# Performance work log

Measured on AMD Instinct MI355X. Metric: run time of the kernel, lower is better.

Reference implementation:

```python
"""Two-layer interleaved hybrid decoder trunk: FoX forgetting attention (layer 0) and RetNet multi-scale retention (layer 1).

Each layer is a single pre-RMSNorm mixer sub-layer: one combined input projection whose columns are
partitioned into the layer's main causal mixer heads, 4 memory cross-attention heads and a SiLU gate
path spanning the whole mixing width. The head-group outputs are concatenated, multiplied by SiLU(gate),
and sent through one output projection, then added to the residual stream. A final RMSNorm closes the trunk.

Inputs:  x (BATCH, SEQ, D_MODEL), mem (BATCH, N_MEM, D_MODEL), plus parameters.
Output:  (BATCH, SEQ, D_MODEL)
"""
import math
import jax, jax.numpy as jnp
from jax import lax
import numpy as np

D_MODEL = 1024
BATCH = 8
SEQ = 2048
DEPTH = 2

N_MIXERS = 2
HEAD_DIM = 128
N_MAIN_HEADS = 12
N_MEM_HEADS = 4
N_MEM = 256
INNER = (N_MAIN_HEADS + N_MEM_HEADS) * HEAD_DIM
MAIN_W = N_MAIN_HEADS * HEAD_DIM
MEM_W = N_MEM_HEADS * HEAD_DIM
RET_KEY_DIM = HEAD_DIM // 2
BLOCK_Q = 128
RET_CHUNK = 128
ROPE_BASE = 10000.0
EPS = 1e-6
NEG = -1e30
FOX_IN = 3 * MAIN_W + N_MAIN_HEADS + MEM_W + INNER
RET_IN = 2 * N_MAIN_HEADS * RET_KEY_DIM + MAIN_W + MEM_W + INNER
N_FOX = len(range(0, DEPTH, N_MIXERS))
N_RET = len(range(1, DEPTH, N_MIXERS))


def rmsnorm(x, g):
    xf = x.astype(jnp.float32)
    y = xf * lax.rsqrt(jnp.mean(xf * xf, axis=-1, keepdims=True) + EPS)
    return (y * g.astype(jnp.float32)).astype(x.dtype)


def split_cols(t, sizes):
    idx = list(np.cumsum(sizes)[:-1])
    return jnp.split(t, idx, axis=-1)


def rotary(t, pos):
    half = t.shape[-1] // 2
    inv = 1.0 / (ROPE_BASE ** (jnp.arange(half, dtype=jnp.float32) / half))
    ang = pos[:, None] * inv[None, :]
    cos = jnp.cos(ang)[None, :, None, :].astype(t.dtype)
    sin = jnp.sin(ang)[None, :, None, :].astype(t.dtype)
    t1, t2 = t[..., :half], t[..., half:]
    return jnp.concatenate([t1 * cos - t2 * sin, t1 * sin + t2 * cos], axis=-1)


def fox_attention(q, k, v, f_logit, b_f):
    B, S, _ = q.shape
    H, d = N_MAIN_HEADS, HEAD_DIM
    q = q.reshape(B, S, H, d).transpose(0, 2, 1, 3)
    k = k.reshape(B, S, H, d).transpose(0, 2, 1, 3)
    v = v.reshape(B, S, H, d).transpose(0, 2, 1, 3)
    log_f = jax.nn.log_sigmoid(f_logit.astype(jnp.float32) + b_f.astype(jnp.float32))
    c = jnp.cumsum(log_f, axis=1).transpose(0, 2, 1)
    nb = S // BLOCK_Q
    qb = q.reshape(B, H, nb, BLOCK_Q, d).transpose(2, 0, 1, 3, 4)
    cb = c.reshape(B, H, nb, BLOCK_Q).transpose(2, 0, 1, 3)
    starts = jnp.arange(nb, dtype=jnp.int32) * BLOCK_Q
    key_pos = jnp.arange(S, dtype=jnp.int32)
    scale = 1.0 / math.sqrt(d)

    def block(args):
        qi, ci, st = args
        qpos = st + jnp.arange(BLOCK_Q, dtype=jnp.int32)
        s = jnp.einsum('bhqd,bhkd->bhqk', qi, k).astype(jnp.float32) * scale
        s = s + ci[..., None] - c[:, :, None, :]
        mask = key_pos[None, :] <= qpos[:, None]
        s = jnp.where(mask[None, None], s, NEG)
        p = jax.nn.softmax(s, axis=-1).astype(v.dtype)
        return jnp.einsum('bhqk,bhkd->bhqd', p, v)

    out = lax.map(block, (qb, cb, starts))
    return out.transpose(1, 0, 3, 2, 4).reshape(B, S, H * d)


def retention(q, k, v):
    B, S, _ = q.shape
    H, dk, dv, C = N_MAIN_HEADS, RET_KEY_DIM, HEAD_DIM, RET_CHUNK
    pos = jnp.arange(S, dtype=jnp.float32)
    qf = rotary(q.reshape(B, S, H, dk).astype(jnp.float32), pos)
    kf = rotary(k.reshape(B, S, H, dk).astype(jnp.float32), pos) * (dk ** -0.5)
    vf = v.reshape(B, S, H, dv).astype(jnp.float32)
    lg = jnp.log1p(-jnp.exp2(-5.0 - jnp.arange(H, dtype=jnp.float32)))
    n = jnp.arange(C, dtype=jnp.float32)
    diff = n[:, None] - n[None, :]
    d_inner = jnp.where(diff[None] >= 0, jnp.exp(lg[:, None, None] * jnp.maximum(diff, 0.0)[None]), 0.0)
    xi = jnp.exp(lg[:, None] * (n[None, :] + 1.0))
    zeta = jnp.exp(lg[:, None] * (C - 1.0 - n[None, :]))
    g_chunk = jnp.exp(lg * C)
    nc = S // C

    def to_chunks(t):
        return t.reshape(B, nc, C, H, t.shape[-1]).transpose(1, 0, 3, 2, 4)

    def step(R, xs):
        qc, kc, vc = xs
        inner = jnp.einsum('bhnd,bhmd->bhnm', qc, kc) * d_inner[None]
        o = jnp.einsum('bhnm,bhme->bhne', inner, vc)
        o = o + jnp.einsum('bhnd,bhde->bhne', qc, R) * xi[None, :, :, None]
        R = g_chunk[None, :, None, None] * R + jnp.einsum('bhmd,bhme->bhde', kc * zeta[None, :, :, None], vc)
        return R, o

    R0 = jnp.zeros((B, H, dk, dv), jnp.float32)
    _, out = lax.scan(step, R0, (to_chunks(qf), to_chunks(kf), to_chunks(vf)))
    out = out.transpose(1, 0, 3, 2, 4).reshape(B, S, H, dv)
    out = out * lax.rsqrt(jnp.mean(out * out, axis=-1, keepdims=True) + EPS)
    return out.reshape(B, S, H * dv).astype(q.dtype)


def mem_cross_attention(q_mem, mem_n, w_kv):
    B, S, _ = q_mem.shape
    kv = mem_n @ w_kv
    km, vm = split_cols(kv, [MEM_W, MEM_W])
    q = q_mem.reshape(B, S, N_MEM_HEADS, HEAD_DIM)
    km = km.reshape(B, -1, N_MEM_HEADS, HEAD_DIM)
    vm = vm.reshape(B, -1, N_MEM_HEADS, HEAD_DIM)
    s = jnp.einsum('bshd,bmhd->bhsm', q, km).astype(jnp.float32) / math.sqrt(HEAD_DIM)
    p = jax.nn.softmax(s, axis=-1).astype(vm.dtype)
    return jnp.einsum('bhsm,bmhd->bshd', p, vm).reshape(B, S, MEM_W)


def setup_inputs(seed: int = 0) -> dict:
    key = jax.random.key(seed)
    ks = jax.random.split(key, 10)
    f32 = jnp.float32
    x = jax.random.normal(ks[0], (BATCH, SEQ, D_MODEL), f32)
    mem = jax.random.normal(ks[1], (BATCH, N_MEM, D_MODEL), f32)
    norm_g = 1.0 + 0.02 * jax.random.normal(ks[2], (DEPTH, D_MODEL), f32)
    fox_w_in = jax.random.normal(ks[3], (N_FOX, D_MODEL, FOX_IN), f32) * D_MODEL ** -0.5
    fox_b_f = 3.0 + 0.5 * jax.random.normal(ks[4], (N_FOX, N_MAIN_HEADS), f32)
    ret_w_in = jax.random.normal(ks[5], (N_RET, D_MODEL, RET_IN), f32) * D_MODEL ** -0.5
    mem_norm_g = 1.0 + 0.02 * jax.random.normal(ks[6], (D_MODEL,), f32)
    w_mem_kv = jax.random.normal(ks[7], (DEPTH, D_MODEL, 2 * MEM_W), f32) * D_MODEL ** -0.5
    w_out = jax.random.normal(ks[8], (DEPTH, INNER, D_MODEL), f32) * INNER ** -0.5
    final_norm_g = 1.0 + 0.02 * jax.random.normal(ks[9], (D_MODEL,), f32)
    return {"x": x, "mem": mem, "norm_g": norm_g, "fox_w_in": fox_w_in, "fox_b_f": fox_b_f,
            "ret_w_in": ret_w_in, "mem_norm_g": mem_norm_g, "w_mem_kv": w_mem_kv,
            "w_out": w_out, "final_norm_g": final_norm_g}


def reference(x, mem, norm_g, fox_w_in, fox_b_f, ret_w_in, mem_norm_g, w_mem_kv, w_out, final_norm_g):
    mem_n = rmsnorm(mem, mem_norm_g)
    for i in range(DEPTH):
        h = rmsnorm(x, norm_g[i])
        j = i // N_MIXERS
        if i % N_MIXERS == 0:
            proj = h @ fox_w_in[j]
            q, k, v, f_logit, q_mem, z = split_cols(
                proj, [MAIN_W, MAIN_W, MAIN_W, N_MAIN_HEADS, MEM_W, INNER])
            main = fox_attention(q, k, v, f_logit, fox_b_f[j])
        else:
            proj = h @ ret_w_in[j]
            qk_w = N_MAIN_HEADS * RET_KEY_DIM
            q, k, v, q_mem, z = split_cols(proj, [qk_w, qk_w, MAIN_W, MEM_W, INNER])
            main = retention(q, k, v)
        memo = mem_cross_attention(q_mem, mem_n, w_mem_kv[i])
        o = jnp.concatenate([main, memo], axis=-1) * jax.nn.silu(z)
        x = x + o @ w_out[i]
    return rmsnorm(x, final_norm_g)
```

## Files before the change

### kernel.hip

```cpp
#include <hip/hip_runtime.h>
#include <hip/hip_bf16.h>
#include <hip/hip_cooperative_groups.h>
#include <cstdio>
#include <cstdint>
namespace cg = cooperative_groups;

#ifndef MK_MULTI_LAUNCH
#define MK_MULTI_LAUNCH 0
#endif

constexpr int NB = 8, SEQ = 2048, DM = 1024, MROWS = NB * SEQ;
constexpr int NH = 12, NHM = 4, HD = 128, NMEM = 256;
constexpr int MAIN_W = NH * HD, MEM_W = NHM * HD, INNER = MAIN_W + MEM_W;
constexpr int FOX_IN = 3 * MAIN_W + NH + MEM_W + INNER;
constexpr int RET_IN = 2 * NH * 64 + MAIN_W + MEM_W + INNER;
constexpr int PITCH = 7168;
constexpr int NPROJ0 = 7168, NPROJ1 = 5632;
constexpr int L0_Q = 0, L0_K = 1536, L0_V = 3072, L0_QM = 4608, L0_Z = 5120;
constexpr int L1_Q = 0, L1_K = 768, L1_V = 1536, L1_QM = 3072, L1_Z = 3584, L1_H = 5632;
constexpr float EPS = 1e-6f;
constexpr float SQRT_HD = 11.313708498984761f;

constexpr size_t MiB = 1u << 20;
constexpr size_t WS_WIN = 0, WS_WKV = 14 * MiB, WS_WOUT = 16 * MiB, WS_PROJ = 20 * MiB, WS_MEMN = 244 * MiB, WS_KVM = 248 * MiB,
// ... 245 lines not shown
#pragma unroll
        for (int r = 0; r < 16; ++r) p1[r] = __builtin_amdgcn_exp2f(p1[r]);
        float ps = 0;
#pragma unroll
        for (int r = 0; r < 16; ++r) ps += p0[r];
#pragma unroll
        for (int r = 0; r < 16; ++r) ps += p1[r];
        { auto rr = __builtin_amdgcn_permlane32_swap(__float_as_uint(ps), __float_as_uint(ps), false, false);
          ps = __uint_as_float(rr[0]) + __uint_as_float(rr[1]); }
        l_reg = l_reg * alpha + ps;
    }
    PK4(p0, 0, pa0); PK4(p0, 8, pa1); PK4(p1, 0, pa2); PK4(p1, 8, pa3);
}
#undef PK4
template <int KB, int NQF>
__device__ __forceinline__ void qkt(f32x16& p0, f32x16& p1, const char* K_lds, int r32, int hi, const bf16x8* qr) {
    p0 = f32x16{}; p1 = f32x16{};
    const char* kb[4];
#pragma unroll
    for (int dd = 0; dd < 4; ++dd) kb[dd] = K_lds + KB * SHM_K + KSWZ(r32, (dd * 16 + hi * 8) * 2);
#pragma unroll
    for (int d0 = 0; d0 < NQF; ++d0) { const char* a = kb[d0 & 3] + (d0 >> 2) * 128;
        bf16x8 b0 = *reinterpret_cast<const bf16x8*>(a);
        bf16x8 b1 = *reinterpret_cast<const bf16x8*>(a + 32 * 256);
        p0 = __builtin_amdgcn_mfma_f32_32x32x16_bf16(b0, qr[d0], p0, 0, 0, 0);
        p1 = __builtin_amdgcn_mfma_f32_32x32x16_bf16(b1, qr[d0], p1, 0, 0, 0); }
}
template <int VB>
__device__ __forceinline__ void pv_tile(f32x16* o, int vb0, bf16x8 pa0, bf16x8 pa1, bf16x8 pa2, bf16x8 pa3) {
#define TRRD(dst, off) asm volatile("ds_read_b64_tr_b16 %0, %1 offset:%2" : "=&v"(dst) : "v"(vb0), "i"(off) : "memory")
#define PV_D0(d0) do { s16x4 l0, l1, l2, l3, h0, h1, h2, h3; constexpr int b_ = VB * SHM_V + v_rd_off(d0, 0, 0); \
        TRRD(l0, b_); TRRD(h0, b_ + 2048); TRRD(l1, b_ + 4096); TRRD(h1, b_ + 6144); TRRD(l2, b_ + 8192); TRRD(h2, b_ + 10240); TRRD(l3, b_ + 12288); TRRD(h3, b_ + 14336); \
        asm volatile("s_waitcnt lgkmcnt(0)" ::: "memory"); SBAR();   \
        o[d0] = __builtin_amdgcn_mfma_f32_32x32x16_bf16(pa0, (bf16x8){l0[0], l0[1], l0[2], l0[3], h0[0], h0[1], h0[2], h0[3]}, o[d0], 0, 0, 0);   \
        o[d0] = __builtin_amdgcn_mfma_f32_32x32x16_bf16(pa1, (bf16x8){l1[0], l1[1], l1[2], l1[3], h1[0], h1[1], h1[2], h1[3]}, o[d0], 0, 0, 0);   \
        o[d0] = __builtin_amdgcn_mfma_f32_32x32x16_bf16(pa2, (bf16x8){l2[0], l2[1], l2[2], l2[3], h2[0], h2[1], h2[2], h2[3]}, o[d0], 0, 0, 0);   \
        o[d0] = __builtin_amdgcn_mfma_f32_32x32x16_bf16(pa3, (bf16x8){l3[0], l3[1], l3[2], l3[3], h3[0], h3[1], h3[2], h3[3]}, o[d0], 0, 0, 0); } while (0)
    PV_D0(0); PV_D0(1); PV_D0(2); PV_D0(3);
#undef PV_D0
#undef TRRD
}

struct BlockRef { unsigned q, k, v, o, z, cs; int P0; float lg2; };
struct Seam { bf16x8 qr[8]; bf16x8 st_v0, st_v1, st_k0, st_k1; };
#define GLD8(base, off) (*(const bf16x8*)((const char*)(base) + (off)))
#define VMW() asm volatile("s_waitcnt vmcnt(0)" ::: "memory")
#define VMWN(n) asm volatile("s_waitcnt vmcnt(%0)" :: "i"(n) : "memory")
#define SLOAD_H(Kp, Vp, k0) do { S.st_v0 = GLD8((Vp) + (size_t)(k0) * (LDKV * 2), kvoff); S.st_v1 = GLD8((Vp) + (size_t)((k0) + 32) * (LDKV * 2), kvoff);              \
                         if (sc < DQ) { S.st_k0 = GLD8((Kp) + (size_t)(k0) * (LDKV * 2), kvoff); S.st_k1 = GLD8((Kp) + (size_t)((k0) + 32) * (LDKV * 2), kvoff); } } while (0)
#define SWRITE_HK(bf) do { if (sc < DQ) { *(bf16x8*)(K_lds + (bf) * SHM_K + kws) = S.st_k0; *(bf16x8*)(K_lds + (bf) * SHM_K + kws + 32 * 256) = S.st_k1; } } while (0)
#define SWRITE_HV(bf) do { *(bf16x8*)(V_lds + (bf) * SHM_V + vst0) = S.st_v0; *(bf16x8*)(V_lds + (bf) * SHM_V + vst0 + 8192) = S.st_v1; } while (0)
#define SWRITE_H(bf) do { SWRITE_HV(bf); SWRITE_HK(bf); } while (0)
template <int MODE>
__device__ __forceinline__ void mix_prime(const BlockRef& cur, const char* wsb, char* lds, Seam& S) {
    constexpr int DQ = MODE == 2 ? 64 : 128, NQF = DQ / 16, LDKV = MODE == 1 ? 1024 : PITCH;
    const int tid = threadIdx.x, wid = __builtin_amdgcn_readfirstlane(tid >> 6), lane = tid & 63, r32 = lane & 31, hi = lane >> 5;
    const int sr = tid >> 4, sc = (tid & 15) * 8, kws = KSWZ(sr, sc * 2); char* K_lds = lds + 2 * SHM_V;
    const unsigned qoff = (unsigned)(((wid * QBLK + r32) * LDQ + hi * 8) * 2), kvoff = (unsigned)((sr * LDKV + sc) * 2);
#pragma unroll
    for (int d0 = 0; d0 < NQF; ++d0) S.qr[d0] = GLD8(wsb + cur.q + d0 * 32, qoff);
    SLOAD_H(wsb + cur.k, wsb + cur.v, 0);
    if (MODE == 0) { const f32x4 c = *(const f32x4*)(wsb + cur.cs + tid * 16); *(f32x4*)((float*)(lds + OFF_CS) + tid * 4) = c; }
    VMW(); SWRITE_HK(0);
    __syncthreads();
}
template <int MODE>
__device__ __forceinline__ void mix_block(const BlockRef& cur, const BlockRef& nxt, const char* wsb, char* lds, Seam& S, int par) {
    constexpr int DQ = MODE == 2 ? 64 : 128, NQF = DQ / 16, LDKV = MODE == 1 ? 1024 : PITCH; constexpr bool CAUSAL = MODE != 1, SOFTMAX = MODE != 2;
    const int tid = threadIdx.x, wid = __builtin_amdgcn_readfirstlane(tid >> 6), lane = tid & 63, r32 = lane & 31, hi = lane >> 5;
    const int NT = CAUSAL ? cur.P0 / KVBLK + 4 : NMEM / KVBLK;
    const int qlo = cur.P0 + wid * QBLK, qm = qlo + r32 - 4 * hi;
    char* V_lds = lds; char* K_lds = lds + 2 * SHM_V;
    float* ws = (float*)(lds + OFF_WS) + wid * 64; float* li_l = ws, * al_l = ws + 32;
    const float* cs_cur = (const float*)(lds + OFF_CS) + par * SEQ; float* cs_nxt = (float*)(lds + OFF_CS) + (par ^ 1) * SEQ;
    float m_reg = -1e30f, l_reg = 0; f32x16 o[4] = {};
    const int sr = tid >> 4, sc = (tid & 15) * 8, vst0 = v_st(sr, sc), kws = KSWZ(sr, sc * 2);
    const int vb0 = (int)(uintptr_t)V_lds + v_rd_base(lane);
    const char* Kh = wsb + cur.k; const char* Vh = wsb + cur.v;
    const unsigned qoff = (unsigned)(((wid * QBLK + r32) * LDQ + hi * 8) * 2), kvoff = (unsigned)((sr * LDKV + sc) * 2), eoff = (unsigned)(((wid * QBLK + 4 * hi) * LDQ + r32) * 2);
    const float lg2 = cur.lg2;
    float g1 = 1.f, g2 = 1.f, g3 = 1.f, g32 = 1.f;
    if (MODE == 2) { g1 = __uint_as_float(__builtin_amdgcn_readfirstlane(__float_as_uint(__builtin_amdgcn_exp2f(-lg2)))); g2 = g1 * g1; g3 = g2 * g1;
        g32 = __uint_as_float(__builtin_amdgcn_readfirstlane(__float_as_uint(__builtin_amdgcn_exp2f(-32.f * lg2)))); }
#define RESC(a) do { if (SOFTMAX) { if (__any((a) < 1.f)) { if (hi == 0) al_l[r32] = (a); asm volatile("s_waitcnt lgkmcnt(0)" ::: "memory");              \
                     for (int d_ = 0; d_ < 4; ++d_) for (int r = 0; r < 16; ++r) o[d_][r] *= al_l[crow(r, hi)]; } } } while (0)
#define KBASE(t) ((t) * KVBLK)
#define SCORE_FIX(P0_, P1_, mnX, alX, t) do { const int kb_ = KBASE(t);                                                                    \
        if (MODE == 0) { bias_tile(P0_, P1_, cs_cur + kb_ + 4 * hi, cs_cur[qlo + r32]); }                                                      \
        if (MODE == 2) { decay_tile(P0_, P1_, qm - kb_, lg2, g1, g2, g3, g32, kb_ + KVBLK - 1 > qlo); }                            \
        else { if (CAUSAL && (kb_ + KVBLK - 1 > qlo)) mask_tile(P0_, P1_, qm - kb_); partialSM(P0_, P1_, m_reg, mnX, alX); } } while (0)
#define SEAM_K0() do { VMWN(NQF); SWRITE_HK(0); SBAR(); if (MODE == 0) { const f32x4 c_ = *(const f32x4*)(wsb + nxt.cs + tid * 16); *(f32x4*)(cs_nxt + tid * 4) = c_; } SBAR(); } while (0)
    f32x16 pA0, pA1, pB0, pB1; float mnA = 0, mnB = 0, alA = 1.f, alB = 1.f; bf16x8 pa0, pa1, pa2, pa3;
    SWRITE_HV(0); SBAR();
    if (NT > 1) { SLOAD_H(Kh, Vh, KBASE(1)); }
    SBAR(); qkt<0, NQF>(pA0, pA1, K_lds, r32, hi, S.qr);
    SCORE_FIX(pA0, pA1, mnA, alA, 0);
    if (NT > 1) { VMW(); SWRITE_H(1); }
    __syncthreads();
#define HALF_STEP(PX0, PX1, mnX, alX, PY0, PY1, alY, t, KB, VB, SB) do {                                                      \
        SBAR(); qkt<KB, NQF>(PX0, PX1, K_lds, r32, hi, S.qr);                                                                 \
        finishSM<SOFTMAX>(PY0, PY1, alY, l_reg, pa0, pa1, pa2, pa3); SBAR();                                                  \
        if ((t) + 1 < NT) { SLOAD_H(Kh, Vh, KBASE((t) + 1)); SBAR(); }                                                  \
        pv_tile<VB>(o, vb0, pa0, pa1, pa2, pa3); SCORE_FIX(PX0, PX1, mnX, alX, (t));                                          \
        __syncthreads();                                                                                                      \
        if ((t) + 1 < NT) { VMW(); SWRITE_H(SB); }                                                                            \
        RESC(alX); __syncthreads(); } while (0)
    for (int t = 1; t + 1 < NT; t += 2) {
        HALF_STEP(pB0, pB1, mnB, alB, pA0, pA1, alA, t, 1, 0, 0);
        HALF_STEP(pA0, pA1, mnA, alA, pB0, pB1, alB, t + 1, 0, 1, 1);
    }
    const bool even = (NT & 1) == 0;
    if (even) { SBAR(); qkt<1, NQF>(pB0, pB1, K_lds, r32, hi, S.qr); SBAR(); }
    SLOAD_H(wsb + nxt.k, wsb + nxt.v, 0);
    SBAR();
#pragma unroll
    for (int d0 = 0; d0 < NQF; ++d0) S.qr[d0] = GLD8(wsb + nxt.q + d0 * 32, qoff);
    SBAR();
    finishSM<SOFTMAX>(pA0, pA1, alA, l_reg, pa0, pa1, pa2, pa3); SBAR();
    pv_tile<0>(o, vb0, pa0, pa1, pa2, pa3);
    if (even) { SCORE_FIX(pB0, pB1, mnB, alB, NT - 1); __syncthreads(); RESC(alB);
        finishSM<SOFTMAX>(pB0, pB1, alB, l_reg, pa0, pa1, pa2, pa3); SBAR(); pv_tile<1>(o, vb0, pa0, pa1, pa2, pa3); }
    SBAR(); SEAM_K0();
// ... 80 lines not shown
__device__ __forceinline__ void xcd_barrier(const XcdBarrier& b) {
    asm volatile("s_waitcnt vmcnt(0)" ::: "memory");
    __syncthreads();
    if (threadIdx.x == 0) {
        unsigned* bar = b.bar;
        __builtin_amdgcn_s_waitcnt(0);
        unsigned nloc = b.st[0], nx = b.st[1];
        if (nloc == 0u) { xcd_barrier_complete(bar, b.x, nloc, nx); b.st[0] = nloc; b.st[1] = nx; }
        const unsigned old = xb_add(&bar[XB_XSUB(b.x)], 1u);
        const unsigned gen = old / nloc;
        if (old + 1u == (gen + 1u) * nloc) {
            __builtin_amdgcn_fence(__ATOMIC_RELEASE, "agent");
            asm volatile("s_waitcnt vmcnt(0)" ::: "memory");
            const unsigned og = xb_add(&bar[XB_TOP], 1u);
            const unsigned tg = og / nx;
            if (og + 1u == (tg + 1u) * nx) xb_add(&bar[XB_TOPGEN], 1u);
            else XB_SPIN(xb_ld(&bar[XB_TOPGEN]) == tg, bar);
            __builtin_amdgcn_fence(__ATOMIC_ACQUIRE, "agent");
            xb_add(&bar[XB_XGEN(b.x)], 1u);
            asm volatile("s_waitcnt vmcnt(0)" ::: "memory");
        } else {
            XB_SPIN(xb_ld(&bar[XB_XGEN(b.x)]) == gen, bar);
            __builtin_amdgcn_fence(__ATOMIC_ACQUIRE, "agent");
            asm volatile("s_waitcnt vmcnt(0)" ::: "memory");
        }
    }
    __syncthreads();
}
constexpr int NTHR = 512;
constexpr int LDS_BYTES = att::LDS_BYTES + 128;
static_assert(LDS_BYTES >= 131072 + 128 && LDS_BYTES <= 160 * 1024, "LDS budget");
struct Args { const float* in[10]; float* out; unsigned char* ws; int ph_lo, ph_hi; };

__device__ __forceinline__ float wave_sum(float v) {
    v = dpp_xadd<0xB1>(v); v = dpp_xadd<0x4E>(v); v = dpp_xadd<0x141>(v); v = dpp_xadd<0x140>(v);
    { auto r = __builtin_amdgcn_permlane16_swap(__float_as_uint(v), __float_as_uint(v), false, false); v = __uint_as_float(r[0]) + __uint_as_float(r[1]); }
    { auto r = __builtin_amdgcn_permlane32_swap(__float_as_uint(v), __float_as_uint(v), false, false); v = __uint_as_float(r[0]) + __uint_as_float(r[1]); }
    return v;
}
__device__ __forceinline__ void load_row(const float* xr, int lane, f32x4 (&y)[4]) {
#pragma unroll
    for (int i = 0; i < 4; ++i) y[i] = *(const f32x4*)(xr + 256 * i + 4 * lane);
}
__device__ __forceinline__ void rms_row(const float* g, bf16_t* outr, int lane, f32x4 (&y)[4]) {
    float ss = 0.f;
#pragma unroll
    for (int i = 0; i < 4; ++i) ss += y[i][0] * y[i][0] + y[i][1] * y[i][1] + y[i][2] * y[i][2] + y[i][3] * y[i][3];
    ss = wave_sum(ss);
    const float rs = 1.0f / sqrtf(ss * (1.0f / 1024.0f) + EPS);
#pragma unroll
    for (int i = 0; i < 4; ++i) { const f32x4 gg = *(const f32x4*)(g + 256 * i + 4 * lane); y[i] = y[i] * rs * gg;
        u32x2 w; w.x = cvtpk(y[i][0], y[i][1]); w.y = cvtpk(y[i][2], y[i][3]); *(u32x2*)(outr + 256 * i + 4 * lane) = w; }
}
template <class Map>
__device__ __forceinline__ void transpose_tiles(const float* W, int ldw, int K, int N, bf16_t* Wt, float* tile, int& tcount, int G, int c, const Map& srcmap) {
    const int tid = threadIdx.x; const int ntk = K / 128, ntn = N / 64;
    for (int t = 0; t < ntk * ntn; ++t, ++tcount) {
        if (tcount % G != c) continue;
        const int k0 = (t % ntk) * 128, n0 = (t / ntk) * 64;
        float v[16];
        { const int n = tid & 63, kk = tid >> 6; const int sn = srcmap(n0 + n);
#pragma unroll
          for (int i = 0; i < 16; ++i) v[i] = W[(size_t)(k0 + kk + 8 * i) * ldw + sn];
          __syncthreads();
#pragma unroll
          for (int i = 0; i < 16; ++i) tile[(kk + 8 * i) * 65 + n] = v[i]; }
        __syncthreads();
        { const int k = (tid & 63) * 2, nn = tid >> 6;
#pragma unroll
          for (int i = 0; i < 8; ++i) { const int n = nn + 8 * i; *(unsigned*)(Wt + (size_t)(n0 + n) * K + k0 + k) = cvtpk(tile[k * 65 + n], tile[(k + 1) * 65 + n]); } }
    }
}
struct MapL0 { __device__ int operator()(int n) const { return n < 4608 ? n : n + 12; } };
struct MapL1 { __device__ int operator()(int n) const { if (n >= 1536) return n; const int p = n & 63; return (n & ~63) + (p & 1) * 32 + (p >> 1); } };
struct MapId { __device__ int operator()(int n) const { return n; } };

__device__ __constant__ const unsigned char DEAL_MAIN[8][8] = {
    { 0 * 8 + 7, 0 * 8 + 5, 0xFF, 0xFF, 0xFF, 0xFF, 0xFF, 0xFF }, { 1 * 8 + 7, 1 * 8 + 5, 0xFF, 0xFF, 0xFF, 0xFF, 0xFF, 0xFF }, { 2 * 8 + 7, 2 * 8 + 5, 0xFF, 0xFF, 0xFF, 0xFF, 0xFF, 0xFF },
    { 0 * 8 + 6, 0 * 8 + 4, 0 * 8 + 1, 0xFF, 0xFF, 0xFF, 0xFF, 0xFF }, { 1 * 8 + 6, 1 * 8 + 4, 1 * 8 + 1, 0xFF, 0xFF, 0xFF, 0xFF, 0xFF }, { 2 * 8 + 6, 2 * 8 + 4, 2 * 8 + 1, 0xFF, 0xFF, 0xFF, 0xFF, 0xFF },
    { 0 * 8 + 3, 1 * 8 + 3, 0 * 8 + 2, 1 * 8 + 2, 0xFF, 0xFF, 0xFF, 0xFF }, { 2 * 8 + 3, 2 * 8 + 2, 0 * 8 + 0, 1 * 8 + 0, 2 * 8 + 0, 0xFF, 0xFF, 0xFF } };
__device__ __constant__ const unsigned char DEAL_MEM_N[8] = { 1, 1, 1, 1, 1, 1, 0, 2 };
__device__ __constant__ const unsigned char DEAL_MEM_S[8] = { 0, 1, 2, 3, 4, 5, 6, 6 };
template <int MODE>
__device__ __forceinline__ bool get_block(int layer, int G, int c, int k, att::BlockRef& r) {
    const bool tab = (G == 256); const int vcu = (c & 7) * 32 + (c >> 3), grp = vcu >> 3, slot = vcu & 7;
    if (MODE == 1) {
        int L;
        if (tab) { if (k >= DEAL_MEM_N[slot]) return false; L = grp * 8 + DEAL_MEM_S[slot] + k; }
        else { L = c + k * G; if (L >= NB * NHM * 8) return false; }
        const int qb = L & 7, hm = (L >> 3) & 3, b = L >> 5;
        const int qcol = (layer == 0 ? L0_QM : L1_QM) + hm * 128, zcol = (layer == 0 ? L0_Z : L1_Z) + MAIN_W + hm * 128;
        const unsigned rowoff = (unsigned)WS_PROJ + (unsigned)(b * SEQ + qb * 256) * (unsigned)(PITCH * 2);
        const unsigned kv = (unsigned)WS_KVM + (unsigned)(b * NMEM) * 2048u + hm * 256;
        r.q = rowoff + qcol * 2; r.o = r.q; r.z = rowoff + zcol * 2; r.k = kv; r.v = kv + 1024; r.cs = 0; r.P0 = 0; r.lg2 = 0.f;
        return true;
    } else {
        int bh, qb;
        if (tab) { if (k >= 8) return false; const unsigned e = DEAL_MAIN[slot][k]; if (e == 0xFFu) return false; bh = grp * 3 + (int)(e >> 3); qb = (int)(e & 7u); }
        else { const int item = c + (k >> 1) * G; if (item >= NB * NH * 4) return false; const int x = item & 3; bh = item >> 2; qb = (k & 1) ? 7 - x : x; }
        const int b = bh / NH, h = bh % NH;
        const unsigned rowb = (unsigned)WS_PROJ + (unsigned)(b * SEQ) * (unsigned)(PITCH * 2), row0 = rowb + (unsigned)(qb * 256) * (unsigned)(PITCH * 2);
        if (MODE == 0) {
            r.q = row0 + (L0_Q + h * 128) * 2; r.o = r.q; r.z = row0 + (L0_Z + h * 128) * 2;
            r.k = rowb + (L0_K + h * 128) * 2; r.v = rowb + (L0_V + h * 128) * 2;
            r.cs = (unsigned)WS_CS + (unsigned)bh * (SEQ * 4); r.lg2 = 0.f;
        } else {
            r.q = row0 + (L1_Q + h * 64) * 2; r.o = row0 + (L1_H + h * 128) * 2; r.z = row0 + (L1_Z + h * 128) * 2;
            r.k = rowb + (L1_K + h * 64) * 2; r.v = rowb + (L1_V + h * 128) * 2;
            r.cs = 0; r.lg2 = __uint_as_float(__builtin_amdgcn_readfirstlane(__float_as_uint(log1pf(-exp2f(-5.0f - (float)h)) * 1.4426950408889634f)));
        }
        r.P0 = qb * 256;
        return true;
    }
}
template <int MODE>
__device__ __forceinline__ void run_stream(int layer, int G, int c, const char* wsb, char* lds) {
    att::BlockRef cur, nxt; int k = 0;
    if (!get_block<MODE>(layer, G, c, 0, cur)) return;
    att::Seam S; int par = 0;
    att::mix_prime<MODE>(cur, wsb, lds, S);
    for (;;) {
        const bool has = get_block<MODE>(layer, G, c, k + 1, nxt);
        if (!has) nxt = cur;
        att::mix_block<MODE>(cur, nxt, wsb, lds, S, par);
        if (!has) break;
        cur = nxt; ++k; par ^= 1;
    }
}
__device__ __forceinline__ void p0_body(unsigned char* lds, int tid, int lane, int wid, int G, int c, const float* x, const float* mem, const float* norm_g, const float* fox_w_in,
                                        const float* fox_b_f, const float* mem_norm_g, const float* w_mem_kv, const float* w_out, bf16_t* h0, float* cs, bf16_t* memn, float* rot,
                                        bf16_t* Wt_in, bf16_t* Wt_kv, bf16_t* Wt_out) {
        float* Wf = (float*)lds;
        float* tile = (float*)(lds + 49152);
        for (int i = tid; i < 3 * 1024; i += NTHR) { const int k = i / 3, q = i % 3; const f32x4 w = *(const f32x4*)(fox_w_in + (size_t)k * FOX_IN + 4608 + 4 * q);
            Wf[(4 * q + 0) * 1024 + k] = w[0]; Wf[(4 * q + 1) * 1024 + k] = w[1]; Wf[(4 * q + 2) * 1024 + k] = w[2]; Wf[(4 * q + 3) * 1024 + k] = w[3]; }
        __syncthreads();
        { int row = c * 8 + wid; f32x4 nx[4];
          if (row < MROWS) load_row(x + (size_t)row * DM, lane, nx);
          for (; row < MROWS; row += G * 8) {
            f32x4 y[4];
#pragma unroll
            for (int i = 0; i < 4; ++i) y[i] = nx[i];
            if (row + G * 8 < MROWS) load_row(x + (size_t)(row + G * 8) * DM, lane, nx);
            rms_row(norm_g, h0 + (size_t)row * DM, lane, y);
            float myv = 0.f;
#pragma unroll
            for (int j = 0; j < 12; ++j) { float a = 0.f;
#pragma unroll
                for (int i = 0; i < 4; ++i) { const f32x4 w = *(const f32x4*)(Wf + j * 1024 + 256 * i + 4 * lane); a += y[i][0] * w[0] + y[i][1] * w[1] + y[i][2] * w[2] + y[i][3] * w[3]; }
                a = wave_sum(a); if (lane == j) myv = a; }
            if (lane < 12) { const float t = myv + fox_b_f[lane];
                const float ls = t >= 0.f ? -log1pf(expf(-t)) : t - log1pf(expf(t));
                const int b = row / SEQ, s = row % SEQ; cs[((size_t)b * NH + lane) * SEQ + s] = ls; }
          } }
        for (int row = c * 8 + wid; row < NB * NMEM; row += G * 8) { f32x4 y[4]; load_row(mem + (size_t)row * DM, lane, y); rms_row(mem_norm_g, memn + (size_t)row * DM, lane, y); }
        for (int i = c * NTHR + tid; i < SEQ * 32; i += G * NTHR) { const int pos = i >> 5, j = i & 31;
            const float inv = 1.0f / powf(10000.0f, (float)j / 32.0f); const float ang = (float)pos * inv;
            rot[2 * i] = cosf(ang); rot[2 * i + 1] = sinf(ang); }
        int tc = 0;
        transpose_tiles(fox_w_in, FOX_IN, DM, NPROJ0, Wt_in, tile, tc, G, c, MapL0());
        transpose_tiles(w_mem_kv, 1024, DM, 1024, Wt_kv, tile, tc, G, c, MapId());
        transpose_tiles(w_out, DM, INNER, DM, Wt_out, tile, tc, G, c, MapId());
        __syncthreads();
}
__device__ __forceinline__ void p4_body(unsigned char* lds, int tid, int lane, int wid, int G, int c, const float* out, const float* norm_g, const float* ret_w_in, const float* w_mem_kv,
                                        const float* w_out, bf16_t* proj, bf16_t* Wt_in, bf16_t* Wt_kv, bf16_t* Wt_out) {
        float* tile = (float*)(lds + 49152);
        { int row = c * 8 + wid; f32x4 nx[4];
          if (row < MROWS) load_row(out + (size_t)row * DM, lane, nx);
          for (; row < MROWS; row += G * 8) {
            f32x4 y[4];
#pragma unroll
            for (int i = 0; i < 4; ++i) y[i] = nx[i];
            if (row + G * 8 < MROWS) load_row(out + (size_t)(row + G * 8) * DM, lane, nx);
            rms_row(norm_g + DM, proj + (size_t)row * PITCH + L1_H, lane, y);
          } }
        int tc = 0;
        transpose_tiles(ret_w_in, RET_IN, DM, NPROJ1, Wt_in, tile, tc, G, c, MapL1());
        transpose_tiles(w_mem_kv + (size_t)DM * 1024, 1024, DM, 1024, Wt_kv, tile, tc, G, c, MapId());
        transpose_tiles(w_out + (size_t)INNER * DM, DM, INNER, DM, Wt_out, tile, tc, G, c, MapId());
        __syncthreads();
}
__global__ void __launch_bounds__(NTHR, 2) mk_fwd(Args args) {
    extern __shared__ __attribute__((aligned(16))) unsigned char lds[];
    const int tid = threadIdx.x, lane = tid & 63, wid = __builtin_amdgcn_readfirstlane(tid >> 6);
    const int G = gridDim.x, c = blockIdx.x;
    typedef const __attribute__((address_space(4))) Args* KArgP;
    KArgP ap = (KArgP)__builtin_amdgcn_kernarg_segment_ptr();
#define PH_ARGS asm volatile("" : "+s"(ap)); unsigned char* ws = ap->ws; float* out = ap->out;                                                           \
    const float* x = ap->in[0]; const float* mem = ap->in[1]; const float* norm_g = ap->in[2]; const float* fox_w_in = ap->in[3]; const float* fox_b_f = ap->in[4]; \
    const float* ret_w_in = ap->in[5]; const float* mem_norm_g = ap->in[6]; const float* w_mem_kv = ap->in[7]; const float* w_out = ap->in[8]; const float* final_g = ap->in[9]; \
    bf16_t* Wt_in = (bf16_t*)(ws + WS_WIN); bf16_t* Wt_kv = (bf16_t*)(ws + WS_WKV); bf16_t* Wt_out = (bf16_t*)(ws + WS_WOUT);                              \
    bf16_t* proj = (bf16_t*)(ws + WS_PROJ); bf16_t* memn = (bf16_t*)(ws + WS_MEMN); bf16_t* kvm = (bf16_t*)(ws + WS_KVM);                                   \
    float* cs = (float*)(ws + WS_CS); float* rot = (float*)(ws + WS_ROT); bf16_t* h0 = (bf16_t*)out;                                                       \
    (void)x; (void)mem; (void)norm_g; (void)fox_w_in; (void)fox_b_f; (void)ret_w_in; (void)mem_norm_g; (void)w_mem_kv; (void)w_out; (void)final_g;       \
    (void)Wt_in; (void)Wt_kv; (void)Wt_out; (void)proj; (void)memn; (void)kvm; (void)cs; (void)rot; (void)h0
    const int lo = ap->ph_lo, hi_ = ap->ph_hi;
#ifndef PROBE_PHASE
#define PROBE_PHASE -1
#endif
#if PROBE_PHASE >= 0
#define REPS(k) for (int rep_ = 0; rep_ < ((k) == PROBE_PHASE ? 2 : 1); ++rep_)
#define DRY false
#else
#define REPS(k)
#define DRY false
#endif
#ifndef PH_MASK
#define PH_MASK 0x1ff
#endif
#define IN(k) (((PH_MASK >> (k)) & 1) && lo <= (k) && (k) < hi_)
    volatile LAS unsigned* bst = (volatile LAS unsigned*)((LAS unsigned char*)lds + (LDS_BYTES - 16));
    if (tid < 4) bst[tid] = 0u;
    __syncthreads();
    XcdBarrier xbar; xbar.bar = (unsigned*)(ap->ws + WS_CTL); xbar.x = 0; xbar.st = bst;
    if (IN(0) && IN(2)) xbar = xcd_barrier_post((unsigned*)(ap->ws + WS_CTL), bst);
#define SEAM(k) do { if (IN(k) && IN((k) + 1)) { if ((k) == 0) { cg::this_grid().sync(); } else { xcd_barrier(xbar); } } } while (0)

    if (IN(0)) { PH_ARGS;
        p0_body(lds, tid, lane, wid, G, c, x, mem, norm_g, fox_w_in, fox_b_f, mem_norm_g, w_mem_kv, w_out, h0, cs, memn, rot, Wt_in, Wt_kv, Wt_out);
        if (PROBE_PHASE == 0) p0_body(lds, tid, lane, wid, G, c, x, mem, norm_g, fox_w_in, fox_b_f, mem_norm_g, w_mem_kv, w_out, h0, cs, memn, rot, Wt_in, Wt_kv, Wt_out);
    }
    SEAM(0);
    if (IN(1)) { PH_ARGS;
        float* wt = (float*)lds;
        for (int seq = c; seq < NB * NH; seq += G) {
            float* p = cs + (size_t)seq * SEQ + tid * 4; f32x4 v = *(const f32x4*)p;
            v[1] += v[0]; v[2] += v[1]; v[3] += v[2];
            float tot = v[3], inc = tot;
#pragma unroll
            for (int d = 1; d < 64; d <<= 1) { const float n = __shfl_up(inc, d); if (lane >= d) inc += n; }
            __syncthreads();
            if (lane == 63) wt[wid] = inc;
            __syncthreads();
            float base = inc - tot; for (int w = 0; w < wid; ++w) base += wt[w];
            v = (v + base) * SQRT_HD; *(f32x4*)p = v;
        }
        __syncthreads();
        { pg8::Gemm g{h0, Wt_in, MROWS, NPROJ0, DM, DM, DM, 1 << 30, 0}; pg8::StaticOrder S; S.init(MROWS, NPROJ0, G, c, PROBE_PHASE == 1 ? 2 : 1);
          pg8::EpiBf16 E{proj, PITCH}; pg8::gemm_phase<pg8::EpiBf16, pg8::StaticOrder>((PG8_LAS unsigned char*)lds, g, S, E); }
        { pg8::Gemm g{memn, Wt_kv, NB * NMEM, 1024, DM, DM, DM, 1 << 30, 0}; pg8::StaticOrder S; S.init(NB * NMEM, 1024, G, c);
          pg8::EpiBf16 E{kvm, 1024}; pg8::gemm_phase<pg8::EpiBf16, pg8::StaticOrder>((PG8_LAS unsigned char*)lds, g, S, E); }
    }
    SEAM(1);
    if (IN(2)) { PH_ARGS;
#ifndef NO_M0
        run_stream<0>(0, G, c, (const char*)ws, (char*)lds);
#endif
#ifndef NO_M1
        run_stream<1>(0, G, c, (const char*)ws, (char*)lds);
#endif
    }
    SEAM(2);
    if (IN(3)) { PH_ARGS;
        pg8::Gemm g{proj + L0_Q, Wt_out, MROWS, DM, INNER, PITCH, INNER, MAIN_W / 64, (L0_QM - MAIN_W) * 2}; pg8::StaticOrder S; S.init(MROWS, DM, G, c, PROBE_PHASE == 3 ? 2 : 1);
        pg8::EpiRes E{x, out, DM}; pg8::gemm_phase<pg8::EpiRes, pg8::StaticOrder>((PG8_LAS unsigned char*)lds, g, S, E);
    }
    SEAM(3);
    if (IN(4)) { PH_ARGS;
        p4_body(lds, tid, lane, wid, G, c, out, norm_g, ret_w_in, w_mem_kv, w_out, proj, Wt_in, Wt_kv, Wt_out);
        if (PROBE_PHASE == 4) p4_body(lds, tid, lane, wid, G, c, out, norm_g, ret_w_in, w_mem_kv, w_out, proj, Wt_in, Wt_kv, Wt_out);
    }
    SEAM(4);
    if (IN(5)) { PH_ARGS;
        { pg8::Gemm g{proj + L1_H, Wt_in, MROWS, NPROJ1, DM, PITCH, DM, 1 << 30, 0}; pg8::StaticOrder S; S.init(MROWS, NPROJ1, G, c, PROBE_PHASE == 5 ? 2 : 1);
          pg8::EpiRot E{proj, PITCH, rot}; pg8::gemm_phase<pg8::EpiRot, pg8::StaticOrder>((PG8_LAS unsigned char*)lds, g, S, E); }
        { pg8::Gemm g{memn, Wt_kv, NB * NMEM, 1024, DM, DM, DM, 1 << 30, 0}; pg8::StaticOrder S; S.init(NB * NMEM, 1024, G, (c + G / 2) % G);
          pg8::EpiBf16 E{kvm, 1024}; pg8::gemm_phase<pg8::EpiBf16, pg8::StaticOrder>((PG8_LAS unsigned char*)lds, g, S, E); }
    }
    SEAM(5);
    if (IN(6)) { PH_ARGS;
#ifndef NO_M2
        if (PROBE_PHASE == 6) run_stream<2>(1, G, c, (const char*)ws, (char*)lds);
        run_stream<2>(1, G, c, (const char*)ws, (char*)lds);
#endif
#ifndef NO_M1
        run_stream<1>(1, G, c, (const char*)ws, (char*)lds);
#endif
    }
    SEAM(6);
    if (IN(7)) { PH_ARGS;
        pg8::Gemm g{proj + L1_H, Wt_out, MROWS, DM, INNER, PITCH, INNER, MAIN_W / 64, (L1_QM - (L1_H + MAIN_W)) * 2}; pg8::StaticOrder S; S.init(MROWS, DM, G, c);
        pg8::EpiRes E{out, out, DM}; pg8::gemm_phase<pg8::EpiRes, pg8::StaticOrder>((PG8_LAS unsigned char*)lds, g, S, E);
    }
    SEAM(7);
    if (IN(8)) { PH_ARGS;
        for (int row = c * 8 + wid; row < MROWS; row += G * 8) {
            float* xr = out + (size_t)row * DM; f32x4 y[4]; float ss = 0.f;
#pragma unroll
            for (int i = 0; i < 4; ++i) { y[i] = *(const f32x4*)(xr + 256 * i + 4 * lane); ss += y[i][0] * y[i][0] + y[i][1] * y[i][1] + y[i][2] * y[i][2] + y[i][3] * y[i][3]; }
            ss = wave_sum(ss); const float rs = 1.0f / sqrtf(ss * (1.0f / 1024.0f) + EPS);
#pragma unroll
            for (int i = 0; i < 4; ++i) { const f32x4 gg = *(const f32x4*)(final_g + 256 * i + 4 * lane); *(f32x4*)(xr + 256 * i + 4 * lane) = y[i] * rs * gg; }
        }
    }
#undef IN
#undef SEAM
}

extern "C" void kernel_launch(void* const* d_in, const int* in_sizes, int n_in, void* d_out, int out_size, void* d_ws, size_t ws_size, hipStream_t stream) {
    static int grid = 0;
    if (grid == 0) {
        if (n_in != 10 || ws_size < WS_END) { fprintf(stderr, "kernel_launch: unexpected n_in %d / ws_size %zu\n", n_in, ws_size); grid = -1; return; }
        int dev = 0, cus = 0, per_cu = 0;
        (void)hipGetDevice(&dev); (void)hipDeviceGetAttribute(&cus, hipDeviceAttributeMultiprocessorCount, dev);
        if (hipFuncSetAttribute((const void*)mk_fwd, hipFuncAttributeMaxDynamicSharedMemorySize, LDS_BYTES) != hipSuccess) { fprintf(stderr, "kernel_launch: hipFuncSetAttribute failed\n"); grid = -1; return; }
        if (hipOccupancyMaxActiveBlocksPerMultiprocessor(&per_cu, (const void*)mk_fwd, NTHR, LDS_BYTES) != hipSuccess || per_cu < 1) { fprintf(stderr, "kernel_launch: occupancy query gives %d\n", per_cu); per_cu = 1; }
        (void)hipGetLastError();
        grid = cus * 1;
    }
    if (grid < 0) return;
    Args a{};
    for (int i = 0; i < 10; ++i) a.in[i] = (const float*)d_in[i];
    a.out = (float*)d_out; a.ws = (unsigned char*)d_ws;
#if MK_MULTI_LAUNCH
    for (int p = 0; p < 9; ++p) { a.ph_lo = p; a.ph_hi = p + 1; hipLaunchKernelGGL(mk_fwd, dim3(grid), dim3(NTHR), LDS_BYTES, stream, a); }
#else
    a.ph_lo = 0; a.ph_hi = 9;
    (void)hipMemsetAsync((unsigned char*)d_ws + WS_CTL, 0, 16384, stream);
    void* kargs[] = {&a};
    hipError_t e = hipLaunchCooperativeKernel((const void*)mk_fwd, dim3(grid), dim3(NTHR), kargs, LDS_BYTES, stream);
    if (e != hipSuccess) fprintf(stderr, "kernel_launch: cooperative launch failed: %s (grid %d)\n", hipGetErrorString(e), grid);
#endif
}
```

Before: 1.152 ms.

## Software-pipeline weight transposes and deepen row prefetch in RMSNorm phases

Replaces the per-matrix weight transpose loops with a single flattened tile loop per layer. It assigns tiles round-robin across blocks and prefetches the next tile's global loads before the LDS barrier. The RMSNorm row loops (input norm, layer-1 norm, final norm) now prefetch two rows ahead instead of one, including the final norm, which had no prefetch before. threadIdx.x is also passed into the attention routines through an opaque register copy. The aim is to hide global-memory latency in the bandwidth-bound prologue phases, at the cost of more registers held live.

```diff
diff --git a/kernel.hip b/kernel.hip
--- a/kernel.hip
+++ b/kernel.hip
@@ -321,9 +321,9 @@
 #define SWRITE_HV(bf) do { *(bf16x8*)(V_lds + (bf) * SHM_V + vst0) = S.st_v0; *(bf16x8*)(V_lds + (bf) * SHM_V + vst0 + 8192) = S.st_v1; } while (0)
 #define SWRITE_H(bf) do { SWRITE_HV(bf); SWRITE_HK(bf); } while (0)
 template <int MODE>
-__device__ __forceinline__ void mix_prime(const BlockRef& cur, const char* wsb, char* lds, Seam& S) {
+__device__ __forceinline__ void mix_prime(const BlockRef& cur, const char* wsb, char* lds, Seam& S, const int tid) {
     constexpr int DQ = MODE == 2 ? 64 : 128, NQF = DQ / 16, LDKV = MODE == 1 ? 1024 : PITCH;
-    const int tid = threadIdx.x, wid = __builtin_amdgcn_readfirstlane(tid >> 6), lane = tid & 63, r32 = lane & 31, hi = lane >> 5;
+    const int wid = __builtin_amdgcn_readfirstlane(tid >> 6), lane = tid & 63, r32 = lane & 31, hi = lane >> 5;
     const int sr = tid >> 4, sc = (tid & 15) * 8, kws = KSWZ(sr, sc * 2); char* K_lds = lds + 2 * SHM_V;
     const unsigned qoff = (unsigned)(((wid * QBLK + r32) * LDQ + hi * 8) * 2), kvoff = (unsigned)((sr * LDKV + sc) * 2);
 #pragma unroll
@@ -334,9 +334,9 @@
     __syncthreads();
 }
 template <int MODE>
-__device__ __forceinline__ void mix_block(const BlockRef& cur, const BlockRef& nxt, const char* wsb, char* lds, Seam& S, int par) {
+__device__ __forceinline__ void mix_block(const BlockRef& cur, const BlockRef& nxt, const char* wsb, char* lds, Seam& S, int par, const int tid) {
     constexpr int DQ = MODE == 2 ? 64 : 128, NQF = DQ / 16, LDKV = MODE == 1 ? 1024 : PITCH; constexpr bool CAUSAL = MODE != 1, SOFTMAX = MODE != 2;
-    const int tid = threadIdx.x, wid = __builtin_amdgcn_readfirstlane(tid >> 6), lane = tid & 63, r32 = lane & 31, hi = lane >> 5;
+    const int wid = __builtin_amdgcn_readfirstlane(tid >> 6), lane = tid & 63, r32 = lane & 31, hi = lane >> 5;
     const int NT = CAUSAL ? cur.P0 / KVBLK + 4 : NMEM / KVBLK;
     const int qlo = cur.P0 + wid * QBLK, qm = qlo + r32 - 4 * hi;
     char* V_lds = lds; char* K_lds = lds + 2 * SHM_V;
@@ -523,29 +523,46 @@
     for (int i = 0; i < 4; ++i) { const f32x4 gg = *(const f32x4*)(g + 256 * i + 4 * lane); y[i] = y[i] * rs * gg;
         u32x2 w; w.x = cvtpk(y[i][0], y[i][1]); w.y = cvtpk(y[i][2], y[i][3]); *(u32x2*)(outr + 256 * i + 4 * lane) = w; }
 }
-template <class Map>
-__device__ __forceinline__ void transpose_tiles(const float* W, int ldw, int K, int N, bf16_t* Wt, float* tile, int& tcount, int G, int c, const Map& srcmap) {
-    const int tid = threadIdx.x; const int ntk = K / 128, ntn = N / 64;
-    for (int t = 0; t < ntk * ntn; ++t, ++tcount) {
-        if (tcount % G != c) continue;
-        const int k0 = (t % ntk) * 128, n0 = (t / ntk) * 64;
-        float v[16];
-        { const int n = tid & 63, kk = tid >> 6; const int sn = srcmap(n0 + n);
-#pragma unroll
-          for (int i = 0; i < 16; ++i) v[i] = W[(size_t)(k0 + kk + 8 * i) * ldw + sn];
-          __syncthreads();
-#pragma unroll
-          for (int i = 0; i < 16; ++i) tile[(kk + 8 * i) * 65 + n] = v[i]; }
+template <int LAYER>
+__device__ __forceinline__ void tile_addr(int id, int n, const float* w_in, const float* w_kv, const float* w_out, bf16_t* Wt_in, bf16_t* Wt_kv, bf16_t* Wt_out,
+                                          const float*& src, int& ldw, bf16_t*& dst, int& K) {
+    constexpr int NIN = LAYER == 0 ? NPROJ0 : NPROJ1, LDIN = LAYER == 0 ? FOX_IN : RET_IN;
+    constexpr int T_IN = (DM / 128) * (NIN / 64), T_KV = (DM / 128) * (1024 / 64);
+    if (id < T_IN) { const int k0 = (id & 7) * 128, n0 = (id >> 3) * 64, col = n0 + n; int sn;
+        if (LAYER == 0) sn = col < 4608 ? col : col + 12;
+        else { const int p = col & 63; sn = col >= 1536 ? col : (col & ~63) + (p & 1) * 32 + (p >> 1); }
+        src = w_in + (size_t)k0 * LDIN + sn; ldw = LDIN; dst = Wt_in + (size_t)n0 * DM + k0; K = DM; }
+    else if (id < T_IN + T_KV) { const int t = id - T_IN, k0 = (t & 7) * 128, n0 = (t >> 3) * 64;
+        src = w_kv + (size_t)k0 * 1024 + n0 + n; ldw = 1024; dst = Wt_kv + (size_t)n0 * DM + k0; K = DM; }
+    else { const int t = id - T_IN - T_KV, k0 = (t & 15) * 128, n0 = (t >> 4) * 64;
+        src = w_out + (size_t)k0 * DM + n0 + n; ldw = DM; dst = Wt_out + (size_t)n0 * INNER + k0; K = INNER; }
+}
+template <int LAYER>
+__device__ __forceinline__ void transpose_all(const float* w_in, const float* w_kv, const float* w_out, bf16_t* Wt_in, bf16_t* Wt_kv, bf16_t* Wt_out, float* tile, int G, int c) {
+    constexpr int NIN = LAYER == 0 ? NPROJ0 : NPROJ1;
+    constexpr int T = (DM / 128) * (NIN / 64) + (DM / 128) * (1024 / 64) + (INNER / 128) * (DM / 64);
+    const int tid = threadIdx.x, n = tid & 63, kk = tid >> 6;
+    int id = c; float v[16]; const float* src; int ldw, K; bf16_t* dst;
+    if (id < T) { tile_addr<LAYER>(id, n, w_in, w_kv, w_out, Wt_in, Wt_kv, Wt_out, src, ldw, dst, K);
+#pragma unroll
+        for (int i = 0; i < 16; ++i) v[i] = src[(size_t)(kk + 8 * i) * ldw]; }
+    while (id < T) {
+        const int nid = id + G; float vn[16]; const float* nsrc; int nldw, nK = K; bf16_t* ndst = dst;
+        if (nid < T) { tile_addr<LAYER>(nid, n, w_in, w_kv, w_out, Wt_in, Wt_kv, Wt_out, nsrc, nldw, ndst, nK);
+#pragma unroll
+            for (int i = 0; i < 16; ++i) vn[i] = nsrc[(size_t)(kk + 8 * i) * nldw]; }
+        __syncthreads();
+#pragma unroll
+        for (int i = 0; i < 16; ++i) tile[(kk + 8 * i) * 65 + n] = v[i];
         __syncthreads();
         { const int k = (tid & 63) * 2, nn = tid >> 6;
 #pragma unroll
-          for (int i = 0; i < 8; ++i) { const int n = nn + 8 * i; *(unsigned*)(Wt + (size_t)(n0 + n) * K + k0 + k) = cvtpk(tile[k * 65 + n], tile[(k + 1) * 65 + n]); } }
-    }
-}
-struct MapL0 { __device__ int operator()(int n) const { return n < 4608 ? n : n + 12; } };
-struct MapL1 { __device__ int operator()(int n) const { if (n >= 1536) return n; const int p = n & 63; return (n & ~63) + (p & 1) * 32 + (p >> 1); } };
-struct MapId { __device__ int operator()(int n) const { return n; } };
-
+          for (int i = 0; i < 8; ++i) { const int nc = nn + 8 * i; *(unsigned*)(dst + (size_t)nc * K + k) = cvtpk(tile[k * 65 + nc], tile[(k + 1) * 65 + nc]); } }
+#pragma unroll
+        for (int i = 0; i < 16; ++i) v[i] = vn[i];
+        dst = ndst; K = nK; id = nid;
+    }
+}
 __device__ __constant__ const unsigned char DEAL_MAIN[8][8] = {
     { 0 * 8 + 7, 0 * 8 + 5, 0xFF, 0xFF, 0xFF, 0xFF, 0xFF, 0xFF }, { 1 * 8 + 7, 1 * 8 + 5, 0xFF, 0xFF, 0xFF, 0xFF, 0xFF, 0xFF }, { 2 * 8 + 7, 2 * 8 + 5, 0xFF, 0xFF, 0xFF, 0xFF, 0xFF, 0xFF },
     { 0 * 8 + 6, 0 * 8 + 4, 0 * 8 + 1, 0xFF, 0xFF, 0xFF, 0xFF, 0xFF }, { 1 * 8 + 6, 1 * 8 + 4, 1 * 8 + 1, 0xFF, 0xFF, 0xFF, 0xFF, 0xFF }, { 2 * 8 + 6, 2 * 8 + 4, 2 * 8 + 1, 0xFF, 0xFF, 0xFF, 0xFF, 0xFF },
@@ -589,11 +606,12 @@
     att::BlockRef cur, nxt; int k = 0;
     if (!get_block<MODE>(layer, G, c, 0, cur)) return;
     att::Seam S; int par = 0;
-    att::mix_prime<MODE>(cur, wsb, lds, S);
+    int tid = threadIdx.x; asm volatile("" : "+v"(tid));
+    att::mix_prime<MODE>(cur, wsb, lds, S, tid);
     for (;;) {
         const bool has = get_block<MODE>(layer, G, c, k + 1, nxt);
         if (!has) nxt = cur;
-        att::mix_block<MODE>(cur, nxt, wsb, lds, S, par);
+        att::mix_block<MODE>(cur, nxt, wsb, lds, S, par, tid);
         if (!has) break;
         cur = nxt; ++k; par ^= 1;
     }
@@ -606,13 +624,14 @@
         for (int i = tid; i < 3 * 1024; i += NTHR) { const int k = i / 3, q = i % 3; const f32x4 w = *(const f32x4*)(fox_w_in + (size_t)k * FOX_IN + 4608 + 4 * q);
             Wf[(4 * q + 0) * 1024 + k] = w[0]; Wf[(4 * q + 1) * 1024 + k] = w[1]; Wf[(4 * q + 2) * 1024 + k] = w[2]; Wf[(4 * q + 3) * 1024 + k] = w[3]; }
         __syncthreads();
-        { int row = c * 8 + wid; f32x4 nx[4];
+        { int row = c * 8 + wid; const int RS = G * 8; f32x4 nx[4], nx2[4];
           if (row < MROWS) load_row(x + (size_t)row * DM, lane, nx);
-          for (; row < MROWS; row += G * 8) {
+          if (row + RS < MROWS) load_row(x + (size_t)(row + RS) * DM, lane, nx2);
+          for (; row < MROWS; row += RS) {
             f32x4 y[4];
 #pragma unroll
-            for (int i = 0; i < 4; ++i) y[i] = nx[i];
-            if (row + G * 8 < MROWS) load_row(x + (size_t)(row + G * 8) * DM, lane, nx);
+            for (int i = 0; i < 4; ++i) { y[i] = nx[i]; nx[i] = nx2[i]; }
+            if (row + 2 * RS < MROWS) load_row(x + (size_t)(row + 2 * RS) * DM, lane, nx2);
             rms_row(norm_g, h0 + (size_t)row * DM, lane, y);
             float myv = 0.f;
 #pragma unroll
@@ -628,28 +647,23 @@
         for (int i = c * NTHR + tid; i < SEQ * 32; i += G * NTHR) { const int pos = i >> 5, j = i & 31;
             const float inv = 1.0f / powf(10000.0f, (float)j / 32.0f); const float ang = (float)pos * inv;
             rot[2 * i] = cosf(ang); rot[2 * i + 1] = sinf(ang); }
-        int tc = 0;
-        transpose_tiles(fox_w_in, FOX_IN, DM, NPROJ0, Wt_in, tile, tc, G, c, MapL0());
-        transpose_tiles(w_mem_kv, 1024, DM, 1024, Wt_kv, tile, tc, G, c, MapId());
-        transpose_tiles(w_out, DM, INNER, DM, Wt_out, tile, tc, G, c, MapId());
+        transpose_all<0>(fox_w_in, w_mem_kv, w_out, Wt_in, Wt_kv, Wt_out, tile, G, c);
         __syncthreads();
 }
 __device__ __forceinline__ void p4_body(unsigned char* lds, int tid, int lane, int wid, int G, int c, const float* out, const float* norm_g, const float* ret_w_in, const float* w_mem_kv,
                                         const float* w_out, bf16_t* proj, bf16_t* Wt_in, bf16_t* Wt_kv, bf16_t* Wt_out) {
         float* tile = (float*)(lds + 49152);
-        { int row = c * 8 + wid; f32x4 nx[4];
+        { int row = c * 8 + wid; const int RS = G * 8; f32x4 nx[4], nx2[4];
           if (row < MROWS) load_row(out + (size_t)row * DM, lane, nx);
-          for (; row < MROWS; row += G * 8) {
+          if (row + RS < MROWS) load_row(out + (size_t)(row + RS) * DM, lane, nx2);
+          for (; row < MROWS; row += RS) {
             f32x4 y[4];
 #pragma unroll
-            for (int i = 0; i < 4; ++i) y[i] = nx[i];
-            if (row + G * 8 < MROWS) load_row(out + (size_t)(row + G * 8) * DM, lane, nx);
+            for (int i = 0; i < 4; ++i) { y[i] = nx[i]; nx[i] = nx2[i]; }
+            if (row + 2 * RS < MROWS) load_row(out + (size_t)(row + 2 * RS) * DM, lane, nx2);
             rms_row(norm_g + DM, proj + (size_t)row * PITCH + L1_H, lane, y);
           } }
-        int tc = 0;
-        transpose_tiles(ret_w_in, RET_IN, DM, NPROJ1, Wt_in, tile, tc, G, c, MapL1());
-        transpose_tiles(w_mem_kv + (size_t)DM * 1024, 1024, DM, 1024, Wt_kv, tile, tc, G, c, MapId());
-        transpose_tiles(w_out + (size_t)INNER * DM, DM, INNER, DM, Wt_out, tile, tc, G, c, MapId());
+        transpose_all<1>(ret_w_in, w_mem_kv + (size_t)DM * 1024, w_out + (size_t)INNER * DM, Wt_in, Wt_kv, Wt_out, tile, G, c);
         __syncthreads();
 }
 __global__ void __launch_bounds__(NTHR, 2) mk_fwd(Args args) {
@@ -756,10 +770,16 @@
     }
     SEAM(7);
     if (IN(8)) { PH_ARGS;
-        for (int row = c * 8 + wid; row < MROWS; row += G * 8) {
+        int row = c * 8 + wid; const int RS = G * 8; f32x4 nx[4], nx2[4];
+        if (row < MROWS) load_row(out + (size_t)row * DM, lane, nx);
+        if (row + RS < MROWS) load_row(out + (size_t)(row + RS) * DM, lane, nx2);
+        for (; row < MROWS; row += RS) {
             float* xr = out + (size_t)row * DM; f32x4 y[4]; float ss = 0.f;
 #pragma unroll
-            for (int i = 0; i < 4; ++i) { y[i] = *(const f32x4*)(xr + 256 * i + 4 * lane); ss += y[i][0] * y[i][0] + y[i][1] * y[i][1] + y[i][2] * y[i][2] + y[i][3] * y[i][3]; }
+            for (int i = 0; i < 4; ++i) { y[i] = nx[i]; nx[i] = nx2[i]; }
+            if (row + 2 * RS < MROWS) load_row(out + (size_t)(row + 2 * RS) * DM, lane, nx2);
+#pragma unroll
+            for (int i = 0; i < 4; ++i) ss += y[i][0] * y[i][0] + y[i][1] * y[i][1] + y[i][2] * y[i][2] + y[i][3] * y[i][3];
             ss = wave_sum(ss); const float rs = 1.0f / sqrtf(ss * (1.0f / 1024.0f) + EPS);
 #pragma unroll
             for (int i = 0; i < 4; ++i) { const f32x4 gg = *(const f32x4*)(final_g + 256 * i + 4 * lane); *(f32x4*)(xr + 256 * i + 4 * lane) = y[i] * rs * gg; }
```

Measured after the change: 1.042 ms. -9.6%, faster.
